# Kernel optimization log

Hardware: AMD Instinct MI355X
Metric: run time of the kernel (lower is better)

The kernel has to match this reference:

```python
"""Hybrid chunk-causal streaming-encoder trunk: 4 interleaved post-norm (DeepNorm) layers.

Layer i uses token mixer (i mod 2): 0 = multi-head latent attention (DeepSeek-V3 style,
low-rank compressed q and kv, decoupled rotary key shared across heads, block-causal
chunk mask); 1 = forgetting attention (FoX, data-dependent cumulative log-forget bias,
per-frame causal, no positional encoding). Every layer then applies a dense SwiGLU FFN.
Each sub-layer: h = x*(1+scale)+shift (adaLN from conditioning c), y = sublayer(h),
x <- LayerNorm(alpha*x + (1+gate)*y).

Inputs:  x (BATCH, SEQ, D_MODEL) f32, c (BATCH, D_MODEL) f32, positions (BATCH, SEQ) int32,
         plus per-layer parameters (stacked over layers of the same kind).
Output:  (BATCH, SEQ, D_MODEL)
"""
import jax, jax.numpy as jnp
from jax import lax

D_MODEL = 2048
BATCH = 4
SEQ = 2048
DEPTH = 4

CHUNK = 64
Q_BLOCK = 128
N_MIXERS = 2
N_MLA_LAYERS = (DEPTH + 1) // 2
N_FOX_LAYERS = DEPTH // 2

MLA_HEADS = 16
MLA_Q_LORA = 512
MLA_KV_LORA = 512
MLA_NOPE_DIM = 128
MLA_ROPE_DIM = 64
MLA_V_DIM = 128
ROPE_THETA = 10000.0

FOX_HEADS = 16
FOX_HEAD_DIM = D_MODEL // FOX_HEADS

D_FF = -(-8 * D_MODEL // (3 * 256)) * 256

DEEPNORM_ALPHA = (2 * DEPTH) ** 0.25
DEEPNORM_BETA = (8 * DEPTH) ** -0.25
LN_EPS = 1e-5
RMS_EPS = 1e-6


def _layer_norm(x, g, b):
    xf = x.astype(jnp.float32)
    mu = jnp.mean(xf, axis=-1, keepdims=True)
    var = jnp.mean(jnp.square(xf - mu), axis=-1, keepdims=True)
    y = (xf - mu) * lax.rsqrt(var + LN_EPS)
    return (y * g.astype(jnp.float32) + b.astype(jnp.float32)).astype(x.dtype)


def _rms_norm(x, g):
    xf = x.astype(jnp.float32)
    y = xf * lax.rsqrt(jnp.mean(jnp.square(xf), axis=-1, keepdims=True) + RMS_EPS)
    return (y * g.astype(jnp.float32)).astype(x.dtype)


def _rope_cos_sin(positions, dtype):
    inv_freq = ROPE_THETA ** (-jnp.arange(0, MLA_ROPE_DIM, 2, dtype=jnp.float32) / MLA_ROPE_DIM)
    ang = positions.astype(jnp.float32)[..., None] * inv_freq
    return jnp.cos(ang).astype(dtype), jnp.sin(ang).astype(dtype)


def _rope(x, cos, sin):
    x2 = x.reshape(*x.shape[:-1], MLA_ROPE_DIM // 2, 2)
    x0, x1 = x2[..., 0], x2[..., 1]
    out = jnp.stack([x0 * cos - x1 * sin, x0 * sin + x1 * cos], axis=-1)
    return out.reshape(x.shape)


def _mla(h, positions, w_down, q_norm, w_uq, kv_norm, w_uk, w_uv, w_o):
    """Multi-head latent attention with block-causal chunk mask. h: (B,S,D)."""
    B, S, _ = h.shape
    H = MLA_HEADS
    lat = h @ w_down
    q_lat, kv_lat, k_pe = jnp.split(lat, [MLA_Q_LORA, MLA_Q_LORA + MLA_KV_LORA], axis=-1)
    q = (_rms_norm(q_lat, q_norm) @ w_uq).reshape(B, S, H, MLA_NOPE_DIM + MLA_ROPE_DIM)
    q_nope, q_pe = q[..., :MLA_NOPE_DIM], q[..., MLA_NOPE_DIM:]
    cos, sin = _rope_cos_sin(positions, h.dtype)
    q_pe = _rope(q_pe, cos[:, :, None, :], sin[:, :, None, :])
    k_pe = _rope(k_pe, cos, sin)
    c_kv = _rms_norm(kv_lat, kv_norm)
    k_nope = (c_kv @ w_uk).reshape(B, S, H, MLA_NOPE_DIM)
    v = (c_kv @ w_uv).reshape(B, S, H, MLA_V_DIM)
    scale = (MLA_NOPE_DIM + MLA_ROPE_DIM) ** -0.5
    chunk_id = jnp.arange(S) // CHUNK
    outs = []
    for qs in range(0, S, Q_BLOCK):
        ke = qs + Q_BLOCK
        s = (jnp.einsum('bqhd,bkhd->bhqk', q_nope[:, qs:ke], k_nope[:, :ke])
             + jnp.einsum('bqhr,bkr->bhqk', q_pe[:, qs:ke], k_pe[:, :ke])).astype(jnp.float32) * scale
        mask = chunk_id[qs:ke, None] >= chunk_id[None, :ke]
        p = jax.nn.softmax(jnp.where(mask, s, -jnp.inf), axis=-1).astype(v.dtype)
        outs.append(jnp.einsum('bhqk,bkhd->bqhd', p, v[:, :ke]))
    o = jnp.concatenate(outs, axis=1).reshape(B, S, H * MLA_V_DIM)
    return o @ w_o


def _fox(h, w_in, b_f, w_o):
    """Forgetting attention: logits += sum_{s<j<=t} log sigmoid(w_f.x_j + b_f), per-frame causal."""
    B, S, D = h.shape
    H, Dh = FOX_HEADS, FOX_HEAD_DIM
    proj = h @ w_in
    q, k, v, f_logit = jnp.split(proj, [D, 2 * D, 3 * D], axis=-1)
    q = q.reshape(B, S, H, Dh)
    k = k.reshape(B, S, H, Dh)
    v = v.reshape(B, S, H, Dh)
    log_f = jax.nn.log_sigmoid((f_logit + b_f).astype(jnp.float32))
    cum = jnp.transpose(lax.cumsum(log_f, axis=1), (0, 2, 1))
    scale = Dh ** -0.5
    pos = jnp.arange(S)
    outs = []
    for qs in range(0, S, Q_BLOCK):
        ke = qs + Q_BLOCK
        s = jnp.einsum('bqhd,bkhd->bhqk', q[:, qs:ke], k[:, :ke]).astype(jnp.float32) * scale
        s = s + cum[:, :, qs:ke, None] - cum[:, :, None, :ke]
        mask = pos[qs:ke, None] >= pos[None, :ke]
        p = jax.nn.softmax(jnp.where(mask, s, -jnp.inf), axis=-1).astype(v.dtype)
        outs.append(jnp.einsum('bhqk,bkhd->bqhd', p, v[:, :ke]))
    o = jnp.concatenate(outs, axis=1).reshape(B, S, D)
    return o @ w_o


def _swiglu(h, w1, w3, w2):
    return (jax.nn.silu(h @ w1) * (h @ w3)) @ w2


def _dense(key, shape, fan_in, scale=1.0):
    return jax.random.normal(key, shape, jnp.float32) * (scale * fan_in ** -0.5)


def setup_inputs(seed: int = 0) -> dict:
    key = jax.random.key(seed)
    ks = jax.random.split(key, 32)
    D, L, NA, NB = D_MODEL, DEPTH, N_MLA_LAYERS, N_FOX_LAYERS
    HA, HB = MLA_HEADS, FOX_HEADS
    x = jax.random.normal(ks[0], (BATCH, SEQ, D), jnp.float32)
    c = jax.random.normal(ks[1], (BATCH, D), jnp.float32)
    offset = jax.random.randint(ks[2], (BATCH, 1), 0, 16, dtype=jnp.int32) * CHUNK
    positions = offset + jnp.arange(SEQ, dtype=jnp.int32)[None, :]

    ada_w = _dense(ks[3], (L, D, 6 * D), D, 0.5)
    ada_b = 0.01 * jax.random.normal(ks[4], (L, 6 * D), jnp.float32)
    ln1_g = 1.0 + 0.02 * jax.random.normal(ks[5], (L, D), jnp.float32)
    ln1_b = 0.02 * jax.random.normal(ks[6], (L, D), jnp.float32)
    ln2_g = 1.0 + 0.02 * jax.random.normal(ks[7], (L, D), jnp.float32)
    ln2_b = 0.02 * jax.random.normal(ks[8], (L, D), jnp.float32)
    ffn_w1 = _dense(ks[9], (L, D, D_FF), D)
    ffn_w3 = _dense(ks[10], (L, D, D_FF), D)
    ffn_w2 = _dense(ks[11], (L, D_FF, D), D_FF, DEEPNORM_BETA)

    mla_w_down = _dense(ks[12], (NA, D, MLA_Q_LORA + MLA_KV_LORA + MLA_ROPE_DIM), D)
    mla_q_norm = 1.0 + 0.02 * jax.random.normal(ks[13], (NA, MLA_Q_LORA), jnp.float32)
    mla_w_uq = _dense(ks[14], (NA, MLA_Q_LORA, HA * (MLA_NOPE_DIM + MLA_ROPE_DIM)), MLA_Q_LORA)
    mla_kv_norm = 1.0 + 0.02 * jax.random.normal(ks[15], (NA, MLA_KV_LORA), jnp.float32)
    mla_w_uk = _dense(ks[16], (NA, MLA_KV_LORA, HA * MLA_NOPE_DIM), MLA_KV_LORA)
    mla_w_uv = _dense(ks[17], (NA, MLA_KV_LORA, HA * MLA_V_DIM), MLA_KV_LORA, DEEPNORM_BETA)
    mla_w_o = _dense(ks[18], (NA, HA * MLA_V_DIM, D), HA * MLA_V_DIM, DEEPNORM_BETA)

    fox_wq = _dense(ks[19], (NB, D, D), D)
    fox_wk = _dense(ks[20], (NB, D, D), D)
    fox_wv = _dense(ks[21], (NB, D, D), D, DEEPNORM_BETA)
    fox_wf = _dense(ks[22], (NB, D, HB), D)
    fox_w_in = jnp.concatenate([fox_wq, fox_wk, fox_wv, fox_wf], axis=-1)
    fox_b_f = jax.random.uniform(ks[23], (NB, HB), jnp.float32, 1.0, 4.0)
    fox_w_o = _dense(ks[24], (NB, D, D), D, DEEPNORM_BETA)

    return {
        "x": x, "c": c, "positions": positions,
        "ada_w": ada_w, "ada_b": ada_b,
        "ln1_g": ln1_g, "ln1_b": ln1_b, "ln2_g": ln2_g, "ln2_b": ln2_b,
        "ffn_w1": ffn_w1, "ffn_w3": ffn_w3, "ffn_w2": ffn_w2,
        "mla_w_down": mla_w_down, "mla_q_norm": mla_q_norm, "mla_w_uq": mla_w_uq,
        "mla_kv_norm": mla_kv_norm, "mla_w_uk": mla_w_uk, "mla_w_uv": mla_w_uv, "mla_w_o": mla_w_o,
        "fox_w_in": fox_w_in, "fox_b_f": fox_b_f, "fox_w_o": fox_w_o,
    }


def reference(x, c, positions, ada_w, ada_b, ln1_g, ln1_b, ln2_g, ln2_b,
              ffn_w1, ffn_w3, ffn_w2,
              mla_w_down, mla_q_norm, mla_w_uq, mla_kv_norm, mla_w_uk, mla_w_uv, mla_w_o,
              fox_w_in, fox_b_f, fox_w_o):
    c_act = jax.nn.silu(c)
    for i in range(DEPTH):
        mod = c_act @ ada_w[i] + ada_b[i]
        sh_a, sc_a, g_a, sh_f, sc_f, g_f = [m[:, None, :] for m in jnp.split(mod, 6, axis=-1)]

        h = x * (1.0 + sc_a) + sh_a
        j = i // N_MIXERS
        if i % N_MIXERS == 0:
            y = _mla(h, positions, mla_w_down[j], mla_q_norm[j], mla_w_uq[j],
                     mla_kv_norm[j], mla_w_uk[j], mla_w_uv[j], mla_w_o[j])
        else:
            y = _fox(h, fox_w_in[j], fox_b_f[j], fox_w_o[j])
        x = _layer_norm(DEEPNORM_ALPHA * x + (1.0 + g_a) * y, ln1_g[i], ln1_b[i])

        h = x * (1.0 + sc_f) + sh_f
        y = _swiglu(h, ffn_w1[i], ffn_w3[i], ffn_w2[i])
        x = _layer_norm(DEEPNORM_ALPHA * x + (1.0 + g_f) * y, ln2_g[i], ln2_b[i])
    return x
```

## Files before the change

### kernel.hip

```cpp
#include <hip/hip_runtime.h>
#include <cstdio>
#include <cstdint>

#ifndef PROBE_DUP
#define PROBE_DUP 0
#endif
#ifndef MK_PER_PHASE
#define MK_PER_PHASE 0
#endif

#define LAS __attribute__((address_space(3)))
#define GAS __attribute__((address_space(1)))
typedef _Float16 h16;
typedef _Float16 f16x8 __attribute__((ext_vector_type(8)));
typedef _Float16 f16x2 __attribute__((ext_vector_type(2)));
typedef short s16x4 __attribute__((ext_vector_type(4)));
typedef float f32x2 __attribute__((ext_vector_type(2)));
typedef float f32x4 __attribute__((ext_vector_type(4)));
typedef float f32x16 __attribute__((ext_vector_type(16)));
typedef unsigned u32x2 __attribute__((ext_vector_type(2)));
typedef unsigned u32x4 __attribute__((ext_vector_type(4)));

constexpr int BATCH = 4, SEQ = 2048, M = BATCH * SEQ, D = 2048, NLAYER = 4, FF = 5632;
constexpr int NHEAD = 16, QL = 512, KVL = 512, ROPE_D = 64, NOPE = 128, VD = 128, QKD = NOPE + ROPE_D;
// ... 443 lines not shown
    constexpr int KROWB = Cfg<MODE>::KROWB, NQF = Cfg<MODE>::NQF, PQ = Cfg<MODE>::PQ, PK = Cfg<MODE>::PK, PV = Cfg<MODE>::PV;
    const int tid = opq_v((int)threadIdx.x), wid = __builtin_amdgcn_readfirstlane(tid >> 6), lane = tid & 63, r32 = lane & 31, hi = lane >> 5;
    const int sr = tid >> 4, sc = (tid & 15) * 8;
    const int kws = sr * KROWB + ((sc * 2) ^ ((sr & 7) << 4));
    const int kwp = (tid >> 3) * KROWB + ((256 + (tid & 7) * 16) ^ (((tid >> 3) & 7) << 4));
    lptr K_lds = lds + OFF_K; LAS float* bias_l = (LAS float*)(lds + OFF_BIAS);
    (void)kwp; (void)bias_l;
#pragma unroll
    for (int d0 = 0; d0 < NQF; ++d0) S.qr[d0] = ld8(cur.Q + (size_t)(wid * QBLK + r32) * PQ + d0 * 16 + hi * 8);
    AT_SLOAD(cur, 0); VMW(); AT_SWRITE_K(0);
    __syncthreads();
}
template <int MODE>
__device__ __forceinline__ void attn_block(const BlockRef& cur, const BlockRef& nxt, lptr lds, Seam<MODE>& S) {
    constexpr int KROWB = Cfg<MODE>::KROWB, NQF = Cfg<MODE>::NQF, PQ = Cfg<MODE>::PQ, PK = Cfg<MODE>::PK, PV = Cfg<MODE>::PV;
    const int tid = opq_v((int)threadIdx.x), wid = __builtin_amdgcn_readfirstlane(tid >> 6), lane = tid & 63, r32 = lane & 31, hi = lane >> 5;
    const int NT = cur.P0 / KVBLK + QB / KVBLK;
    const int qlo = cur.P0 + wid * QBLK;
    const int qeff = (MODE == 0) ? (qlo | 63) : qlo;
    const int qm = ((MODE == 0) ? (qlo | 63) : (qlo + r32)) - 4 * hi;
    lptr V_lds = lds + OFF_V; lptr K_lds = lds + OFF_K;
    LAS float* ws = (LAS float*)(lds + OFF_WS) + wid * 64; LAS float* li_l = ws; LAS float* al_l = ws + 32;
    LAS float* bias_l = (LAS float*)(lds + OFF_BIAS);
    float m_reg = -1e30f, l_reg = 0; f32x16 o[4] = {};
    const int sr = tid >> 4, sc = (tid & 15) * 8, vst0 = v_st(sr, sc), vst1 = v_st(32 + sr, sc);
    const int kws = sr * KROWB + ((sc * 2) ^ ((sr & 7) << 4));
    const int kwp = (tid >> 3) * KROWB + ((256 + (tid & 7) * 16) ^ (((tid >> 3) & 7) << 4));
    (void)kwp; (void)bias_l;
    const int vb0 = (int)(unsigned)(uintptr_t)V_lds + v_rd_base(lane);
#define RESC(a) do { if (__any((a) < 1.f)) { if (hi == 0) al_l[r32] = (a); asm volatile("s_waitcnt lgkmcnt(0)" ::: "memory");              \
                     _Pragma("unroll") for (int d_ = 0; d_ < 4; ++d_) _Pragma("unroll") for (int r = 0; r < 16; ++r) o[d_][r] *= al_l[crow(r, hi)]; } } while (0)
#define KBASE(t) ((t) * KVBLK)
#define BIASADD(P0_, P1_, KBUF) do { if constexpr (MODE == 1) { constexpr float C2 = LOG2E * Cfg<1>::SCALE; const LAS float* bb = bias_l + (KBUF) * 64 + 4 * hi;   \
        _Pragma("unroll") for (int g_ = 0; g_ < 4; ++g_) { const f32x4 ba = *(const LAS f32x4*)(bb + 8 * g_), bc = *(const LAS f32x4*)(bb + 32 + 8 * g_);          \
            _Pragma("unroll") for (int e_ = 0; e_ < 4; ++e_) { P0_[4 * g_ + e_] = fmaf(P0_[4 * g_ + e_], C2, ba[e_]); P1_[4 * g_ + e_] = fmaf(P1_[4 * g_ + e_], C2, bc[e_]); } } } } while (0)
#define MASKT(P0_, P1_, t) do { const int kb_ = KBASE(t); if (kb_ + KVBLK - 1 > qeff) mask_tile(P0_, P1_, qm - kb_); } while (0)
#define SEAM_K0() do { VMWN(NQF); AT_SWRITE_K(0); SBAR(); } while (0)
    f32x16 pA0, pA1, pB0, pB1; float mnA, mnB, alA, alB; f16x8 pa0, pa1, pa2, pa3;
    AT_SWRITE_V(0); SBAR();
    AT_SLOAD(cur, KBASE(1));
    SBAR(); qkt<MODE, 0>(pA0, pA1, K_lds, r32, hi, S.qr);
    BIASADD(pA0, pA1, 0); MASKT(pA0, pA1, 0); partialSM<MODE>(pA0, pA1, m_reg, mnA, alA);
    VMW(); AT_SWRITE(1);
    __syncthreads();
#define HALF_STEP(PX0, PX1, mnX, alX, PY0, PY1, alY, t, KB, VB, SB) do {                                                      \
        SBAR(); qkt<MODE, KB>(PX0, PX1, K_lds, r32, hi, S.qr);                                                                \
        finishSM(PY0, PY1, alY, l_reg, pa0, pa1, pa2, pa3); SBAR();                                                           \
        if ((t) + 1 < NT) { AT_SLOAD(cur, KBASE((t) + 1)); SBAR(); }                                                          \
        pv_tile<VB>(o, vb0, pa0, pa1, pa2, pa3); BIASADD(PX0, PX1, KB); MASKT(PX0, PX1, (t)); partialSM<MODE>(PX0, PX1, m_reg, mnX, alX);   \
        __syncthreads();                                                                                                      \
        if ((t) + 1 < NT) { VMW(); AT_SWRITE(SB); }                                                                           \
        RESC(alX); __syncthreads(); } while (0)
    for (int t = 1; t + 1 < NT; t += 2) {
        HALF_STEP(pB0, pB1, mnB, alB, pA0, pA1, alA, t, 1, 0, 0);
        HALF_STEP(pA0, pA1, mnA, alA, pB0, pB1, alB, t + 1, 0, 1, 1);
    }
    SBAR(); qkt<MODE, 1>(pB0, pB1, K_lds, r32, hi, S.qr); SBAR();
    AT_SLOAD(nxt, 0); SBAR();
#pragma unroll
    for (int d0 = 0; d0 < NQF; ++d0) S.qr[d0] = ld8(nxt.Q + (size_t)(wid * QBLK + r32) * PQ + d0 * 16 + hi * 8);
    SBAR();
    finishSM(pA0, pA1, alA, l_reg, pa0, pa1, pa2, pa3); SBAR();
    pv_tile<0>(o, vb0, pa0, pa1, pa2, pa3);
    BIASADD(pB0, pB1, 1); MASKT(pB0, pB1, NT - 1); partialSM<MODE>(pB0, pB1, m_reg, mnB, alB); __syncthreads(); RESC(alB);
    finishSM(pB0, pB1, alB, l_reg, pa0, pa1, pa2, pa3); SBAR(); pv_tile<1>(o, vb0, pa0, pa1, pa2, pa3);
    SBAR(); SEAM_K0();
    if (hi == 0) li_l[r32] = l_reg; asm volatile("s_waitcnt lgkmcnt(0)" ::: "memory");
    float rli[16];
#pragma unroll
    for (int r = 0; r < 16; ++r) rli[r] = __builtin_amdgcn_rcpf(li_l[crow(r, hi)]);
    h16* Ow = cur.O + (size_t)(wid * QBLK) * D;
#pragma unroll
    for (int r = 0; r < 16; ++r) { const int orow = crow(r, hi);
#pragma unroll
        for (int d0 = 0; d0 < 4; ++d0) { const float v = o[d0][r] * rli[r];
            const float vn = __shfl_xor(v, 1);
            if ((r32 & 1) == 0) *(unsigned*)(Ow + (size_t)orow * D + d0 * 32 + r32) = pkh(v, vn); } }
    __syncthreads();
#undef RESC
#undef KBASE
#undef BIASADD
#undef MASKT
#undef SEAM_K0
#undef HALF_STEP
}
template <int MODE>
__device__ __forceinline__ void attn_block_s(const BlockRef& cur, lptr lds) {
    constexpr int KROWB = Cfg<MODE>::KROWB, NQF = Cfg<MODE>::NQF, PQ = Cfg<MODE>::PQ, PK = Cfg<MODE>::PK, PV = Cfg<MODE>::PV;
    const int tid = opq_v((int)threadIdx.x), wid = __builtin_amdgcn_readfirstlane(tid >> 6), lane = tid & 63, r32 = lane & 31, hi = lane >> 5;
    const int NT = cur.P0 / KVBLK + QB / KVBLK;
    const int qlo = cur.P0 + wid * QBLK;
    const int qeff = (MODE == 0) ? (qlo | 63) : qlo;
    const int qm = ((MODE == 0) ? (qlo | 63) : (qlo + r32)) - 4 * hi;
    lptr V_lds = lds + OFF_V; lptr K_lds = lds + OFF_K;
    LAS float* ws = (LAS float*)(lds + OFF_WS) + wid * 64; LAS float* li_l = ws; LAS float* al_l = ws + 32;
    LAS float* bias_l = (LAS float*)(lds + OFF_BIAS);
    float m_reg = -1e30f, l_reg = 0; f32x16 o[4] = {};
    const int sr = tid >> 4, sc = (tid & 15) * 8, vst0 = v_st(sr, sc), vst1 = v_st(32 + sr, sc);
    const int kws = sr * KROWB + ((sc * 2) ^ ((sr & 15) << 4));
    const int kwp = (tid >> 3) * KROWB + 256 + (((tid & 7) * 16) ^ (((tid >> 3) & 15) << 4));
    (void)kwp; (void)bias_l;
    const int vb0 = (int)(unsigned)(uintptr_t)V_lds + v_rd_base(lane);
    unsigned kbv[8];
#pragma unroll
    for (int dd = 0; dd < 8; ++dd) kbv[dd] = (unsigned)(uintptr_t)K_lds + r32 * KROWB + (((dd * 16 + hi * 8) * 2) ^ ((r32 & 15) << 4));
    Seam<MODE> S;
#pragma unroll
    for (int d0 = 0; d0 < NQF; ++d0) S.qr[d0] = ld8(cur.Q + (size_t)(wid * QBLK + r32) * PQ + d0 * 16 + hi * 8);
    AT_SLOAD(cur, 0); VMW(); AT_SWRITE(0); SBAR();
    AT_SLOAD(cur, KVBLK);
    __syncthreads();
    f32x16 p0, p1; float mn, al; f16x8 pa0, pa1, pa2, pa3;
#define RESC(a) do { if (__any((a) < 1.f)) { if (hi == 0) al_l[r32] = (a); asm volatile("s_waitcnt lgkmcnt(0)" ::: "memory");              \
                     _Pragma("unroll") for (int d_ = 0; d_ < 4; ++d_) _Pragma("unroll") for (int r = 0; r < 16; ++r) o[d_][r] *= al_l[crow(r, hi)]; } } while (0)
#define BIASADD(P0_, P1_, KBUF) do { if constexpr (MODE == 1) { constexpr float C2 = LOG2E * Cfg<1>::SCALE; const LAS float* bb = bias_l + (KBUF) * 64 + 4 * hi;   \
        _Pragma("unroll") for (int g_ = 0; g_ < 4; ++g_) { const f32x4 ba = *(const LAS f32x4*)(bb + 8 * g_), bc = *(const LAS f32x4*)(bb + 32 + 8 * g_);          \
            _Pragma("unroll") for (int e_ = 0; e_ < 4; ++e_) { P0_[4 * g_ + e_] = fmaf(P0_[4 * g_ + e_], C2, ba[e_]); P1_[4 * g_ + e_] = fmaf(P1_[4 * g_ + e_], C2, bc[e_]); } } } } while (0)
#define STEP(t, BUF) do { SBAR(); qkt2<MODE, BUF>(p0, p1, kbv, S.qr);                                                \
        BIASADD(p0, p1, BUF); { const int kb_ = (t) * KVBLK; if (kb_ + KVBLK - 1 > qeff) mask_tile(p0, p1, qm - kb_); }           \
        partialSM<MODE>(p0, p1, m_reg, mn, al); finishSM(p0, p1, al, l_reg, pa0, pa1, pa2, pa3); RESC(al); SBAR();              \
        pv_tile<BUF>(o, vb0, pa0, pa1, pa2, pa3); SBAR();                                                                      \
        if ((t) + 1 < NT) { VMW(); AT_SWRITE((BUF) ^ 1); SBAR(); if ((t) + 2 < NT) AT_SLOAD(cur, ((t) + 2) * KVBLK); }            \
        __syncthreads(); } while (0)
    for (int t = 0; t < NT; t += 2) { STEP(t, 0); STEP(t + 1, 1); }
#undef STEP
#undef BIASADD
#undef RESC
    if (hi == 0) li_l[r32] = l_reg; asm volatile("s_waitcnt lgkmcnt(0)" ::: "memory");
    LAS h16* ost = (LAS h16*)(lds + wid * 8192);
#pragma unroll
    for (int r = 0; r < 16; ++r) { const float rl = __builtin_amdgcn_rcpf(li_l[crow(r, hi)]); const int orow = crow(r, hi);
#pragma unroll
        for (int d0 = 0; d0 < 4; ++d0) ost[orow * 128 + d0 * 32 + r32] = (h16)(o[d0][r] * rl); }
    asm volatile("s_waitcnt lgkmcnt(0)" ::: "memory");
    h16* Ow = cur.O + (size_t)(wid * QBLK) * D;
#pragma unroll
    for (int i = 0; i < 8; ++i) { const int row = (lane >> 4) + 4 * i, ch = lane & 15;
        *(u32x4*)(Ow + (size_t)row * D + ch * 8) = *(const LAS u32x4*)(ost + row * 128 + ch * 8); }
    __syncthreads();
}
#undef AT_SLOAD
#undef AT_SWRITE_K
#undef AT_SWRITE_V
#undef AT_SWRITE
#undef VMW
#undef VMWN

template <int MODE>
__device__ __forceinline__ BlockRef make_ref(int L, int pass, const h16* Qb, const h16* Kb, const h16* Vb, h16* Ob, const h16* KPb, const float* BIb) {
    constexpr int PQ = Cfg<MODE>::PQ, PK = Cfg<MODE>::PK, PV = Cfg<MODE>::PV, HD = (MODE == 0) ? QKD : 128;
    const int bh = L >> 2, x = L & 3, qb = pass ? (7 - x) : x, b = bh >> 4, h = bh & 15;
    BlockRef r;
    r.Q = Qb + ((size_t)b * SEQ + (size_t)qb * QB) * PQ + h * HD;
    r.K = Kb + (size_t)b * SEQ * PK + h * 128;
    r.V = Vb + (size_t)b * SEQ * PV + h * 128;
    r.O = Ob + ((size_t)b * SEQ + (size_t)qb * QB) * D + h * 128;
    r.KP = KPb + (size_t)b * SEQ * LATP;
    r.BI = BIb + (size_t)bh * SEQ;
    r.P0 = qb * QB;
    return r;
}
template <int MODE, bool PIPE>
__device__ __forceinline__ void attn_phase(lptr lds, int first, int stride, const h16* Qb, const h16* Kb, const h16* Vb, h16* Ob, const h16* KPb, const float* BIb) {
    constexpr int total = BATCH * NHEAD * 4;
    int L = first; if (L >= total) return;
    if constexpr (PIPE) {
        int pass = 0;
        BlockRef cur = make_ref<MODE>(L, 0, Qb, Kb, Vb, Ob, KPb, BIb);
        Seam<MODE> S;
        attn_prime<MODE>(cur, lds, S);
        for (;;) {
            const bool more_pass = pass == 0, more_item = L + stride < total, last = !more_pass && !more_item;
            int passn = pass + 1, Ln = L;
            if (!more_pass) { passn = 0; Ln = more_item ? L + stride : L; }
            const BlockRef nxt = last ? cur : make_ref<MODE>(Ln, passn, Qb, Kb, Vb, Ob, KPb, BIb);
            attn_block<MODE>(cur, nxt, lds, S);
            if (last) break;
            cur = nxt; pass = passn; L = Ln;
        }
    } else {
        for (; L < total; L += stride)
            for (int pass = 0; pass < 2; ++pass) { const BlockRef cur = make_ref<MODE>(L, pass, Qb, Kb, Vb, Ob, KPb, BIb); attn_block_s<MODE>(cur, lds); }
    }
}
}

typedef GAS unsigned gu32;
#define RLX_AGENT __ATOMIC_RELAXED, __HIP_MEMORY_SCOPE_AGENT
#define XB_TMO      128
#define XB_XCNT(j)  (256  + 64 * (j))
#define XB_XSUB(j)  (1280 + 64 * (j))
#define XB_XGEN(j)  (2304 + 64 * (j))
#define XB_TOP      3328
#define XB_TOPGEN   3392
#define XCD_BAR_WORDS 3456
#define XB_SPIN_CAP (1u << 18)
__device__ __forceinline__ unsigned xb_ld(unsigned* p)              { return __hip_atomic_load(p, __ATOMIC_RELAXED, __HIP_MEMORY_SCOPE_AGENT); }
__device__ __forceinline__ unsigned xb_add(unsigned* p, unsigned v) { return __hip_atomic_fetch_add(p, v, __ATOMIC_RELAXED, __HIP_MEMORY_SCOPE_AGENT); }
__device__ __forceinline__ unsigned xb_xcc_id() { return (unsigned)__builtin_amdgcn_s_getreg((3 << 11) | 20) & 0xFu; }
#define XB_SPIN(cond, bar) do { unsigned _sp = 0; while (cond) { __builtin_amdgcn_s_sleep(1); \
    if ((++_sp & 255u) == 0u) { if (xb_ld(&(bar)[XB_TMO])) break; if (_sp > XB_SPIN_CAP) { atomicAdd(&(bar)[XB_TMO], 1u); break; } } } } while (0)
struct XcdBarrier { unsigned* bar; unsigned x; volatile LAS unsigned* st; };
__device__ __forceinline__ XcdBarrier xcd_barrier_post(unsigned* bar, volatile LAS unsigned* st) {
    XcdBarrier b; b.bar = bar; b.x = xb_xcc_id(); b.st = st;
    if (threadIdx.x == 0) (void)xb_add(&bar[XB_XCNT(b.x)], 1u);
    return b;
}
__device__ __forceinline__ void xcd_barrier_complete(unsigned* bar, unsigned x, unsigned& nloc, unsigned& nx) {
    const unsigned G = gridDim.x * gridDim.y * gridDim.z;
    unsigned sum, cnt, mine, sp = 0u;
    for (;;) {
        sum = 0u; cnt = 0u; mine = 0u;
#pragma unroll
        for (unsigned j = 0; j < 16; ++j) { const unsigned c = xb_ld(&bar[XB_XCNT(j)]); sum += c; cnt += (c > 0u) ? 1u : 0u; mine = (j == x) ? c : mine; }
        if (sum == G) break;
        __builtin_amdgcn_s_sleep(1);
        if ((++sp & 255u) == 0u) { if (xb_ld(&bar[XB_TMO])) break; if (sp > XB_SPIN_CAP) { atomicAdd(&bar[XB_TMO], 1u); break; } }
    }
    nloc = mine > 0u ? mine : 1u; nx = cnt > 0u ? cnt : 1u;
}
__device__ __forceinline__ void xcd_barrier(const XcdBarrier& b) {
    asm volatile("s_waitcnt vmcnt(0)" ::: "memory");
    __syncthreads();
    if (threadIdx.x == 0) {
        unsigned* bar = b.bar;
        __builtin_amdgcn_s_waitcnt(0);
        unsigned nloc = b.st[0], nx = b.st[1];
        if (nloc == 0u) { xcd_barrier_complete(bar, b.x, nloc, nx); b.st[0] = nloc; b.st[1] = nx; }
        const unsigned old = xb_add(&bar[XB_XSUB(b.x)], 1u);
        const unsigned gen = old / nloc;
        if (old + 1u == (gen + 1u) * nloc) {
            __builtin_amdgcn_fence(__ATOMIC_RELEASE, "agent");
            asm volatile("s_waitcnt vmcnt(0)" ::: "memory");
            const unsigned og = xb_add(&bar[XB_TOP], 1u);
            const unsigned tg = og / nx;
            if (og + 1u == (tg + 1u) * nx) xb_add(&bar[XB_TOPGEN], 1u);
            else XB_SPIN(xb_ld(&bar[XB_TOPGEN]) == tg, bar);
            __builtin_amdgcn_fence(__ATOMIC_ACQUIRE, "agent");
            xb_add(&bar[XB_XGEN(b.x)], 1u);
            asm volatile("s_waitcnt vmcnt(0)" ::: "memory");
        } else {
            XB_SPIN(xb_ld(&bar[XB_XGEN(b.x)]) == gen, bar);
            __builtin_amdgcn_fence(__ATOMIC_ACQUIRE, "agent");
            asm volatile("s_waitcnt vmcnt(0)" ::: "memory");
        }
    }
    __syncthreads();
}

__device__ __forceinline__ float wave_sum(float v) {
#pragma unroll
    for (int o = 1; o < 64; o <<= 1) v += __shfl_xor(v, o);
    return v;
}
constexpr int CVT_SCR = 128 * 33 * 4;
__device__ __forceinline__ void cvt_item(const float* W, int K, int N, h16* WT, int rowmode, const float* kscale, LAS float* scr, int item, int lane) {
    const int nblk = (N + 31) / 32, kb = item / nblk, nb = item % nblk, k0 = 128 * kb, n0 = 32 * nb;
    const bool nok = (n0 + (lane & 31)) < N;
    const float* src = W + (size_t)(k0 + (lane >> 5)) * N + n0 + (lane & 31);
    float r[64];
#pragma unroll
    for (int i = 0; i < 64; ++i) r[i] = nok ? src[(size_t)(2 * i) * N] : 0.f;
#pragma unroll
    for (int i = 0; i < 64; ++i) scr[(2 * i + (lane >> 5)) * 33 + (lane & 31)] = r[i];
    LDS_WAIT(); asm volatile("" ::: "memory");
    const int c = lane & 15;
    const int drow0 = rowmode >= 0 ? rowmode + n0 : 256 * (n0 >> 7) + (rowmode == -2 ? 128 : 0) + (n0 & 127);
    f32x4 s0 = (f32x4){1.f, 1.f, 1.f, 1.f}, s1 = s0;
    if (kscale) { s0 = *(const f32x4*)(kscale + k0 + 8 * c); s1 = *(const f32x4*)(kscale + k0 + 8 * c + 4); }
#pragma unroll
    for (int j = 0; j < 8; ++j) { const int n = (lane >> 4) + 4 * j; const LAS float* s = scr + (8 * c) * 33 + n;
        u32x4 o; o.x = pkh(s[0 * 33] * s0[0], s[1 * 33] * s0[1]); o.y = pkh(s[2 * 33] * s0[2], s[3 * 33] * s0[3]); o.z = pkh(s[4 * 33] * s1[0], s[5 * 33] * s1[1]); o.w = pkh(s[6 * 33] * s1[2], s[7 * 33] * s1[3]);
        *(u32x4*)(WT + (size_t)(drow0 + n) * K + k0 + 8 * c) = o; }
    LDS_WAIT(); asm volatile("" ::: "memory");
}

__device__ __forceinline__ void fgate_rows(LAS unsigned char* lds, const h16* Hb, const h16* WfT, const float* bf, float* LOGF, int row0) {
    const int tid = opq_v((int)threadIdx.x), lane = tid & 63, wave = __builtin_amdgcn_readfirstlane(tid >> 6), fr = lane & 15, fq = lane >> 4;
    f32x4 acc0 = {0.f, 0.f, 0.f, 0.f}, acc1 = acc0;
    const h16* a0 = Hb + (size_t)(row0 + fr) * D + wave * 256 + 8 * fq; const h16* a1 = a0 + (size_t)16 * D;
    const h16* bp = WfT + (size_t)fr * D + wave * 256 + 8 * fq;
#pragma unroll
    for (int ks = 0; ks < 8; ++ks) { const f16x8 b = *(const f16x8*)(bp + 32 * ks), x0 = *(const f16x8*)(a0 + 32 * ks), x1 = *(const f16x8*)(a1 + 32 * ks);
        acc0 = __builtin_amdgcn_mfma_f32_16x16x32_f16(b, x0, acc0, 0, 0, 0); acc1 = __builtin_amdgcn_mfma_f32_16x16x32_f16(b, x1, acc1, 0, 0, 0); }
    LAS float* red = (LAS float*)lds;
    *(LAS f32x4*)(red + wave * 512 + fr * 16 + 4 * fq) = acc0; *(LAS f32x4*)(red + wave * 512 + (16 + fr) * 16 + 4 * fq) = acc1;
    __syncthreads();
    { float z = bf[tid & 15];
#pragma unroll
      for (int w = 0; w < 8; ++w) z += red[w * 512 + tid];
      LOGF[(size_t)(row0 + (tid >> 4)) * 16 + (tid & 15)] = fminf(z, 0.f) - log1pf(expf(-fabsf(z))); }
    __syncthreads();
}

struct Args {
    const float* x; const float* c; const int* pos; const float* ada_w; const float* ada_b;
    const float* ln1_g; const float* ln1_b; const float* ln2_g; const float* ln2_b;
    const float* w1; const float* w3; const float* w2;
    const float* w_down; const float* q_norm; const float* w_uq; const float* kv_norm; const float* w_uk; const float* w_uv; const float* mla_wo;
    const float* fox_win; const float* fox_bf; const float* fox_wo;
    float* out; unsigned char* ws; int ph_lo, ph_hi;
};

__device__ __forceinline__ void ln_phase(int gw, int NGW, int lane, const h16* V, float* Xo, float* ST, h16* Ho, const float* g, const float* bt, const float* modl, int sc_idx, int sh_idx) {
    for (int m = gw; m < M; m += NGW) {
        const f16x8* vr = (const f16x8*)(V + (size_t)m * D) + lane;
        float v[32]; float s = 0.f;
#pragma unroll
        for (int j = 0; j < 4; ++j) { const f16x8 t = vr[64 * j];
#pragma unroll
            for (int e = 0; e < 8; ++e) { v[8 * j + e] = (float)t[e]; s += v[8 * j + e]; } }
        const float mean = wave_sum(s) * (1.f / D); float s2 = 0.f;
#pragma unroll
        for (int i = 0; i < 32; ++i) { v[i] -= mean; s2 += v[i] * v[i]; }
        const float rstd = 1.f / sqrtf(wave_sum(s2) * (1.f / D) + LN_EPS);
        if (ST && lane == 0) { f32x2 ms = {mean, rstd}; *(f32x2*)(ST + (size_t)m * 2) = ms; }
        const int b = m >> 11;
#pragma unroll
        for (int j = 0; j < 4; ++j) { const int col = 8 * lane + 512 * j;
            const f32x4 g0 = *(const f32x4*)(g + col), g1 = *(const f32x4*)(g + col + 4), b0 = *(const f32x4*)(bt + col), b1 = *(const f32x4*)(bt + col + 4);
            f32x4 y0, y1;
#pragma unroll
            for (int e = 0; e < 4; ++e) { y0[e] = v[8 * j + e] * rstd * g0[e] + b0[e]; y1[e] = v[8 * j + 4 + e] * rstd * g1[e] + b1[e]; }
            if (Xo) { *(f32x4*)(Xo + (size_t)m * D + col) = y0; *(f32x4*)(Xo + (size_t)m * D + col + 4) = y1; }
            if (Ho) { const float* scp = modl + (size_t)b * MODW + sc_idx * D + col; const float* shp = modl + (size_t)b * MODW + sh_idx * D + col;
                const f32x4 h0 = y0 * (*(const f32x4*)scp + 1.0f) + *(const f32x4*)shp, h1 = y1 * (*(const f32x4*)(scp + 4) + 1.0f) + *(const f32x4*)(shp + 4);
                *(u32x4*)(Ho + (size_t)m * D + col) = pk8(h0, h1); } }
    }
}

constexpr int NPHASE = 3 + 8 * NLAYER;

__global__ void __launch_bounds__(NWAVES * 64, 2) trunk_fwd(Args args) {
    extern __shared__ __attribute__((aligned(16))) unsigned char lds_raw[];
    LAS unsigned char* lds = (LAS unsigned char*)lds_raw;
    volatile LAS unsigned* MISC = (volatile LAS unsigned*)(lds + MISC_OFF);
    const int G = gridDim.x; const int bx = blockIdx.x; const int vcu = (G % 8 == 0) ? (bx % 8) * (G / 8) + bx / 8 : bx;
    const int NGW = G * NWAVES;
#define SITE_IDS() const int tid = opq_v((int)threadIdx.x), lane = tid & 63, wave = __builtin_amdgcn_readfirstlane(tid >> 6), gw = vcu * NWAVES + wave; (void)lane; (void)gw
    unsigned char* ws = args.ws;
    unsigned* ctl = (unsigned*)(ws + WS_CTL);
    float* MOD = (float*)(ws + WS_MOD); float* SSP = (float*)(ws + WS_SSP); float* LOGF = (float*)(ws + WS_LOGF); float* BIAS = (float*)(ws + WS_BIAS);
    float* STATS = (float*)(ws + WS_STATS); float* ROPE = (float*)(ws + WS_ROPE); float* MODP = (float*)(ws + WS_MODP); h16* X = (h16*)(ws + WS_X);
    h16* Hb = (h16*)(ws + WS_H); h16* LAT = (h16*)(ws + WS_LAT); h16* Ob = (h16*)(ws + WS_O); h16* QKV = (h16*)(ws + WS_QKV); h16* HH = (h16*)(ws + WS_HH); h16* Wb = (h16*)(ws + WS_W);
    for (int u = threadIdx.x; u < (LDS_BYTES - LDSCTL_OFF) / 4; u += NWAVES * 64) ((LAS unsigned*)(lds + LDSCTL_OFF))[u] = 0u;
    __syncthreads();
    XcdBarrier bar; bar.bar = ctl + CW_BAR; bar.x = 0; bar.st = nullptr;
    if (!MK_PER_PHASE) bar = xcd_barrier_post(ctl + CW_BAR, MISC + 8);
    const int lo = args.ph_lo, hi = args.ph_hi;
#define IN(k) (lo <= (k) && (k) < hi)
#define NREP(K) ((PROBE_DUP == (K)) ? 2 : 1)
#define REP_FOR(K) _Pragma("unroll") for (int rep = 0; rep < NREP(K); ++rep)
#define REP_DUMMY(K) (NREP(K) == 2 && rep == 0)
#define REP_BAR(K) do { if (rep + 1 < NREP(K)) xcd_barrier(bar); } while (0)
    float* DUMX = (float*)(ws + WS_DUMX); h16* DUMH = (h16*)(ws + WS_DUMH); (void)DUMX; (void)DUMH;
#define SEAM(k) do { if (IN((k) + 1)) { if (MK_PER_PHASE) { } else xcd_barrier(bar); } } while (0)

    if (IN(0)) {
        REP_FOR(1) {
        SITE_IDS();
        LAS float* scr = (LAS float*)(lds + wave * CVT_SCR);
        int off = 0;
        for (int job = 0; job < 26; ++job) {
            int kind, idx; if (job < 14) { kind = job % 7; idx = job / 7; } else { kind = 7 + (job - 14) % 3; idx = (job - 14) / 3; }
            const float* src; int K, N, rowmode = 0; h16* dst; const float* ks = nullptr;
            h16* mla = Wb + W_MLA0 + (size_t)idx * W_MLA_SZ; h16* fox = Wb + W_FOX0 + (size_t)idx * W_FOX_SZ; h16* ffn = Wb + W_FFN0 + (size_t)idx * W_FFN_SZ;
            switch (kind) {
                case 0: src = args.w_down + (size_t)idx * D * LATN; K = D; N = LATN; dst = mla; break;
                case 1: src = args.w_uq + (size_t)idx * QL * QN; K = QL; N = QN; dst = mla + W_DOWN_SZ; ks = args.q_norm + idx * QL; break;
                case 2: src = args.w_uk + (size_t)idx * KVL * (NHEAD * NOPE); K = KVL; N = NHEAD * NOPE; dst = mla + W_DOWN_SZ; rowmode = QN; ks = args.kv_norm + idx * KVL; break;
                case 3: src = args.w_uv + (size_t)idx * KVL * (NHEAD * VD); K = KVL; N = NHEAD * VD; dst = mla + W_DOWN_SZ; rowmode = QN + NHEAD * NOPE; ks = args.kv_norm + idx * KVL; break;
                case 4: src = args.mla_wo + (size_t)idx * D * D; K = D; N = D; dst = mla + W_DOWN_SZ + W_UP_SZ; break;
                case 5: src = args.fox_win + (size_t)idx * D * PROJN; K = D; N = PROJN; dst = fox; break;
                case 6: src = args.fox_wo + (size_t)idx * D * D; K = D; N = D; dst = fox + W_IN_SZ; break;
                case 7: src = args.w1 + (size_t)idx * D * FF; K = D; N = FF; dst = ffn; rowmode = -1; break;
                case 8: src = args.w3 + (size_t)idx * D * FF; K = D; N = FF; dst = ffn; rowmode = -2; break;
                default: src = args.w2 + (size_t)idx * FF * D; K = FF; N = D; dst = ffn + W_13_SZ; break;
            }
            const int nitems = (K / 128) * ((N + 31) / 32);
            int first = gw - off; if (first < 0) first += NGW;
            for (int it = first; it < nitems; it += NGW) cvt_item(src, K, N, dst, rowmode, ks, scr, it, lane);
            off = (off + nitems) % NGW;
        }
        {
            const int gt = vcu * (NWAVES * 64) + tid, NT = G * NWAVES * 64;
            constexpr int ZD = (LATP - LATN) * D / 8, ZI = (PROJNP - 6176) * D / 8;
            for (int i = gt; i < 2 * (ZD + ZI); i += NT) {
                const int j = i / (ZD + ZI), r = i % (ZD + ZI);
                h16* p = (r < ZD) ? Wb + W_MLA0 + (size_t)j * W_MLA_SZ + (size_t)LATN * D + (size_t)r * 8
                                  : Wb + W_FOX0 + (size_t)j * W_FOX_SZ + (size_t)6176 * D + (size_t)(r - ZD) * 8;
                *(u32x4*)p = (u32x4){0u, 0u, 0u, 0u};
            }
        }
        __syncthreads();
        {
            LAS float* cact = (LAS float*)lds;
            LAS f32x4* red = (LAS f32x4*)(lds + 4096);
            for (int u = vcu; u < NLAYER * 12 * 16; u += G) {
                const int l = u / 192, r = u % 192, cb = r / 16, kc = r % 16;
                { const int b = tid >> 7, kk = tid & 127; const float cv = args.c[b * D + kc * 128 + kk]; cact[b * 128 + kk] = cv / (1.0f + __expf(-cv)); }
                __syncthreads();
                const int cg = tid & 255, ks = tid >> 8;
                const float* wp = args.ada_w + ((size_t)l * D + kc * 128 + ks * 64) * MODW + cb * 1024 + 4 * cg;
                f32x4 a0 = {0.f, 0.f, 0.f, 0.f}, a1 = a0, a2 = a0, a3 = a0;
#pragma unroll 8
                for (int kk = 0; kk < 64; ++kk) { const f32x4 w = *(const f32x4*)(wp + (size_t)kk * MODW); const int ki = ks * 64 + kk;
                    a0 += w * cact[ki]; a1 += w * cact[128 + ki]; a2 += w * cact[256 + ki]; a3 += w * cact[384 + ki]; }
                if (ks == 1) { red[cg * 4 + 0] = a0; red[cg * 4 + 1] = a1; red[cg * 4 + 2] = a2; red[cg * 4 + 3] = a3; }
                __syncthreads();
                if (ks == 0) { a0 += red[cg * 4 + 0]; a1 += red[cg * 4 + 1]; a2 += red[cg * 4 + 2]; a3 += red[cg * 4 + 3];
                    float* op = MODP + (((size_t)kc * NLAYER + l) * BATCH) * MODW + cb * 1024 + 4 * cg;
                    *(f32x4*)(op) = a0; *(f32x4*)(op + MODW) = a1; *(f32x4*)(op + 2 * MODW) = a2; *(f32x4*)(op + 3 * MODW) = a3; }
                __syncthreads();
            }
        }
        {
            LAS float* invf = (LAS float*)(lds + 65536);
            if (tid < 32) invf[tid] = (float)exp(-(double)tid * (9.210340371976184 / 32.0));
            __syncthreads();
            const int gt = vcu * (NWAVES * 64) + tid, NT = G * NWAVES * 64;
            for (int e = gt; e < M * 32; e += NT) { const int m = e >> 5, i = e & 31;
                const float ang = (float)args.pos[m] * invf[i];
                const double rev = (double)ang * 0.15915494309189535; const float fr = (float)(rev - rint(rev));
                f32x2 cs; cs[0] = __builtin_amdgcn_cosf(fr); cs[1] = __builtin_amdgcn_sinf(fr);
                *(f32x2*)(ROPE + (size_t)e * 2) = cs; }
            __syncthreads();
        }
        REP_BAR(1); }
        SEAM(0);
    }
    if (IN(1)) {
        SITE_IDS();
        const int gt = vcu * (NWAVES * 64) + tid, NT = G * NWAVES * 64;
        for (int e = gt; e < NLAYER * BATCH * MODW; e += NT) { const int l = e / (BATCH * MODW), n = e % MODW;
            float s = args.ada_b[l * MODW + n];
#pragma unroll
            for (int kc = 0; kc < 16; ++kc) s += MODP[(size_t)kc * NLAYER * BATCH * MODW + e];
            MOD[e] = s; }
        SEAM(1);
    }
    if (IN(2)) {
        SITE_IDS();
        for (int m = gw; m < M; m += NGW) { const int b = m >> 11;
#pragma unroll
            for (int j = 0; j < 8; ++j) { const int col = 4 * lane + 256 * j;
                const f32x4 xv = *(const f32x4*)(args.x + (size_t)m * D + col);
                const f32x4 sc = *(const f32x4*)(MOD + (size_t)b * MODW + 1 * D + col), sh = *(const f32x4*)(MOD + (size_t)b * MODW + 0 * D + col);
                const f32x4 hv = xv * (sc + 1.0f) + sh; u32x2 w; w.x = pkh(hv[0], hv[1]); w.y = pkh(hv[2], hv[3]);
                *(u32x2*)(Hb + (size_t)m * D + col) = w; } }
        SEAM(2);
    }

    for (int l_ = 0; l_ < NLAYER; ++l_) {
        const int l = opq_s(l_);
        const int pb = 3 + 8 * l, j = l >> 1;
        const float* modl = MOD + (size_t)l * BATCH * MODW;
        h16* W13 = Wb + W_FFN0 + (size_t)l * W_FFN_SZ; h16* W2 = W13 + W_13_SZ;
        if ((l & 1) == 0) {
            h16* Wd = Wb + W_MLA0 + (size_t)j * W_MLA_SZ; h16* Wu = Wd + W_DOWN_SZ; h16* Wo = Wu + W_UP_SZ;
            h16* Qb = QKV; h16* KVb = QKV + (size_t)M * QN;
            if (IN(pb + 0)) {
                REP_FOR(2) {
                pg8::Gemm g{Hb, Wd, M, LATP, D, D, 1 << 30, 0}; pg8::StaticOrder S; S.init(M, LATP, G, bx);
                pg8::EpiDown E{LAT, SSP, ROPE};
                pg8::gemm_phase<pg8::EpiDown, pg8::StaticOrder, true, true>(lds, g, S, E);
                REP_BAR(2); }
                SEAM(pb + 0);
            }
            if (IN(pb + 1)) {
                REP_FOR(3) {
                pg8::Gemm g{LAT, Wu, M, UPN, QL, LATP, 12, QL}; pg8::StaticOrder S; S.init(M, UPN, G, bx);
                pg8::EpiUp E{Qb, KVb, SSP, ROPE};
                pg8::gemm_phase<pg8::EpiUp, pg8::StaticOrder, true, true>(lds, g, S, E);
                REP_BAR(3); }
                SEAM(pb + 1);
            }
            if (IN(pb + 2)) {
                REP_FOR(4) {
                att::attn_phase<0, false>((att::lptr)lds, vcu, G, Qb, KVb, KVb + NHEAD * NOPE, Ob, LAT + QL + KVL, BIAS);
                REP_BAR(4); }
                SEAM(pb + 2);
            }
            if (IN(pb + 3)) {
                REP_FOR(5) {
                pg8::Gemm g{Ob, Wo, M, D, D, D, 1 << 30, 0}; pg8::StaticOrder S; S.init(M, D, G, bx);
                pg8::EpiRes E{(l == 0) ? args.x : nullptr, X, REP_DUMMY(5) ? DUMH : X, modl + 2 * D, STATS, args.ln2_g + (l - 1) * D, args.ln2_b + (l - 1) * D};
                pg8::gemm_phase<pg8::EpiRes, pg8::StaticOrder, true, true>(lds, g, S, E);
                REP_BAR(5); }
                SEAM(pb + 3);
            }
        } else {
            h16* Wi = Wb + W_FOX0 + (size_t)j * W_FOX_SZ; h16* Wo = Wi + W_IN_SZ;
            if (IN(pb + 0)) {
                REP_FOR(6) {
                pg8::Gemm g{Hb, Wi, M, PROJP, D, D, 1 << 30, 0}; pg8::StaticOrder S; S.init(M, PROJP, G, bx);
                pg8::EpiProj E{QKV};
                pg8::gemm_phase<pg8::EpiProj, pg8::StaticOrder, true, true>(lds, g, S, E);
                for (int rb = vcu; rb < M / 32; rb += G) fgate_rows(lds, Hb, Wi + (size_t)PROJP * D, args.fox_bf + j * NHEAD, LOGF, rb * 32);
                REP_BAR(6); }
                SEAM(pb + 0);
            }
            if (IN(pb + 1)) {
                SITE_IDS();
                LAS float* wsum = (LAS float*)lds;
                for (int u = bx; u < BATCH * NHEAD; u += G) { const int b = u >> 4, h = u & 15;
                    float v[4];
#pragma unroll
                    for (int q = 0; q < 4; ++q) v[q] = LOGF[((size_t)b * SEQ + 4 * tid + q) * 16 + h];
                    v[1] += v[0]; v[2] += v[1]; v[3] += v[2];
                    float inc = v[3];
#pragma unroll
                    for (int d = 1; d < 64; d <<= 1) { const float t = __shfl_up(inc, d); if (lane >= d) inc += t; }
                    if (lane == 63) wsum[wave] = inc;
                    __syncthreads();
                    float base = inc - v[3];
                    for (int w = 0; w < wave; ++w) base += wsum[w];
                    f32x4 o; o[0] = -(base + v[0]) * LOG2E; o[1] = -(base + v[1]) * LOG2E; o[2] = -(base + v[2]) * LOG2E; o[3] = -(base + v[3]) * LOG2E;
                    *(f32x4*)(BIAS + (size_t)u * SEQ + 4 * tid) = o;
                    __syncthreads(); }
                SEAM(pb + 1);
            }
            if (IN(pb + 2)) {
                REP_FOR(7) {
                att::attn_phase<1, false>((att::lptr)lds, vcu, G, QKV, QKV + D, QKV + 2 * D, Ob, LAT, BIAS);
                REP_BAR(7); }
                SEAM(pb + 2);
            }
            if (IN(pb + 3)) {
                REP_FOR(5) {
                pg8::Gemm g{Ob, Wo, M, D, D, D, 1 << 30, 0}; pg8::StaticOrder S; S.init(M, D, G, bx);
                pg8::EpiRes E{(l == 0) ? args.x : nullptr, X, REP_DUMMY(5) ? DUMH : X, modl + 2 * D, STATS, args.ln2_g + (l - 1) * D, args.ln2_b + (l - 1) * D};
                pg8::gemm_phase<pg8::EpiRes, pg8::StaticOrder, true, true>(lds, g, S, E);
                REP_BAR(5); }
                SEAM(pb + 3);
            }
        }
        if (IN(pb + 4)) {
            REP_FOR(8) {
            SITE_IDS();
            ln_phase(gw, NGW, lane, X, nullptr, REP_DUMMY(8) ? DUMX : STATS, REP_DUMMY(8) ? DUMH : Hb, args.ln1_g + l * D, args.ln1_b + l * D, modl, 4, 3);
            REP_BAR(8); }
            SEAM(pb + 4);
        }
        if (IN(pb + 5)) {
            REP_FOR(9) {
            pg8::Gemm g{Hb, W13, M, 2 * FF, D, D, 1 << 30, 0}; pg8::StaticOrder S; S.init(M, 2 * FF, G, bx);
            pg8::EpiSwiglu E{HH};
            pg8::gemm_phase<pg8::EpiSwiglu, pg8::StaticOrder, true, true>(lds, g, S, E);
            REP_BAR(9); }
            SEAM(pb + 5);
        }
        if (IN(pb + 6)) {
            REP_FOR(10) {
            pg8::Gemm g{HH, W2, M, D, FF, FF, 1 << 30, 0}; pg8::StaticOrder S; S.init(M, D, G, bx);
            pg8::EpiRes E{nullptr, X, REP_DUMMY(10) ? DUMH : X, modl + 5 * D, STATS, args.ln1_g + l * D, args.ln1_b + l * D};
            pg8::gemm_phase<pg8::EpiRes, pg8::StaticOrder, true, true>(lds, g, S, E);
            REP_BAR(10); }
            SEAM(pb + 6);
        }
        if (IN(pb + 7)) {
            REP_FOR(8) {
            SITE_IDS();
            if (l + 1 < NLAYER) ln_phase(gw, NGW, lane, X, nullptr, REP_DUMMY(8) ? DUMX : STATS, REP_DUMMY(8) ? DUMH : Hb, args.ln2_g + l * D, args.ln2_b + l * D, modl + (size_t)BATCH * MODW, 1, 0);
            else ln_phase(gw, NGW, lane, X, REP_DUMMY(8) ? DUMX : args.out, nullptr, nullptr, args.ln2_g + l * D, args.ln2_b + l * D, modl, 1, 0);
            REP_BAR(8); }
            SEAM(pb + 7);
        }
    }
#undef IN
#undef SEAM
#undef NREP
#undef REP_FOR
#undef REP_DUMMY
#undef REP_BAR
}

extern "C" void kernel_launch(void* const* d_in, const int* in_sizes, int n_in, void* d_out, int out_size, void* d_ws, size_t ws_size, hipStream_t stream) {
    static int grid = 0;
    if (grid == 0) {
        if (n_in != 22 || in_sizes[0] != M * D || out_size != M * D || ws_size < WS_END) {
            fprintf(stderr, "kernel_launch: shape/workspace mismatch (n_in %d, in0 %d, out %d, ws %zu, need %zu); nothing launched\n", n_in, n_in > 0 ? in_sizes[0] : -1, out_size, ws_size, (size_t)WS_END); grid = -1; return; }
        int dev = 0, cus = 0, per_cu = 0;
        if (hipGetDevice(&dev) != hipSuccess || hipDeviceGetAttribute(&cus, hipDeviceAttributeMultiprocessorCount, dev) != hipSuccess) { grid = -1; return; }
        if (hipFuncSetAttribute((const void*)trunk_fwd, hipFuncAttributeMaxDynamicSharedMemorySize, LDS_BYTES) != hipSuccess) { fprintf(stderr, "kernel_launch: hipFuncSetAttribute failed\n"); grid = -1; return; }
        if (hipOccupancyMaxActiveBlocksPerMultiprocessor(&per_cu, (const void*)trunk_fwd, NWAVES * 64, LDS_BYTES) != hipSuccess || per_cu < 1)
            fprintf(stderr, "kernel_launch: note: occupancy query reports %d workgroups per CU\n", per_cu);
        (void)hipGetLastError();
        grid = cus;
    }
    if (grid < 0) return;
    if (hipMemsetAsync((char*)d_ws + WS_CTL, 0, CTL_ZERO_BYTES, stream) != hipSuccess) return;
    Args a{};
    a.x = (const float*)d_in[0]; a.c = (const float*)d_in[1]; a.pos = (const int*)d_in[2]; a.ada_w = (const float*)d_in[3]; a.ada_b = (const float*)d_in[4];
    a.ln1_g = (const float*)d_in[5]; a.ln1_b = (const float*)d_in[6]; a.ln2_g = (const float*)d_in[7]; a.ln2_b = (const float*)d_in[8];
    a.w1 = (const float*)d_in[9]; a.w3 = (const float*)d_in[10]; a.w2 = (const float*)d_in[11];
    a.w_down = (const float*)d_in[12]; a.q_norm = (const float*)d_in[13]; a.w_uq = (const float*)d_in[14]; a.kv_norm = (const float*)d_in[15];
    a.w_uk = (const float*)d_in[16]; a.w_uv = (const float*)d_in[17]; a.mla_wo = (const float*)d_in[18];
    a.fox_win = (const float*)d_in[19]; a.fox_bf = (const float*)d_in[20]; a.fox_wo = (const float*)d_in[21];
    a.out = (float*)d_out; a.ws = (unsigned char*)d_ws;
#if MK_PER_PHASE
    for (int p = 0; p < NPHASE; ++p) { a.ph_lo = p; a.ph_hi = p + 1; hipLaunchKernelGGL(trunk_fwd, dim3(grid), dim3(NWAVES * 64), LDS_BYTES, stream, a); }
#else
    a.ph_lo = 0; a.ph_hi = NPHASE;
    hipLaunchKernelGGL(trunk_fwd, dim3(grid), dim3(NWAVES * 64), LDS_BYTES, stream, a);
#endif
    const hipError_t le = hipPeekAtLastError();
    if (le != hipSuccess) fprintf(stderr, "kernel_launch: launch failed: %s\n", hipGetErrorName(le));
}
```

Baseline: 4.026 ms.

## Defer later layers' weight conversion into idle blocks during GEMM phases

```diff
diff --git a/kernel.hip b/kernel.hip
--- a/kernel.hip
+++ b/kernel.hip
@@ -769,6 +769,43 @@
     float* out; unsigned char* ws; int ph_lo, ph_hi;
 };
 
+constexpr int CVT_T_MLA = 10912, CVT_T_FOX = 12560;
+constexpr int CVT_P0E_ODD = 1060, CVT_AE_ODD = 5960;
+constexpr int CVT_P0E_2 = 4400;
+__device__ __forceinline__ bool cvt_job(const Args& args, h16* Wb, int tl, int k, const float*& src, int& K, int& N, h16*& dst, int& rowmode, const float*& ks) {
+    const int j = tl >> 1; int kind;
+    if ((tl & 1) == 0) { if (k > 7) return false; kind = k < 5 ? k : k + 2; }
+    else { if (k > 4) return false; kind = k < 2 ? 5 + k : k + 5; }
+    const int idx = kind < 7 ? j : tl;
+    h16* mla = Wb + W_MLA0 + (size_t)idx * W_MLA_SZ; h16* fox = Wb + W_FOX0 + (size_t)idx * W_FOX_SZ; h16* ffn = Wb + W_FFN0 + (size_t)idx * W_FFN_SZ;
+    rowmode = 0; ks = nullptr;
+    switch (kind) {
+        case 0: src = args.w_down + (size_t)idx * D * LATN; K = D; N = LATN; dst = mla; break;
+        case 1: src = args.w_uq + (size_t)idx * QL * QN; K = QL; N = QN; dst = mla + W_DOWN_SZ; ks = args.q_norm + idx * QL; break;
+        case 2: src = args.w_uk + (size_t)idx * KVL * (NHEAD * NOPE); K = KVL; N = NHEAD * NOPE; dst = mla + W_DOWN_SZ; rowmode = QN; ks = args.kv_norm + idx * KVL; break;
+        case 3: src = args.w_uv + (size_t)idx * KVL * (NHEAD * VD); K = KVL; N = NHEAD * VD; dst = mla + W_DOWN_SZ; rowmode = QN + NHEAD * NOPE; ks = args.kv_norm + idx * KVL; break;
+        case 4: src = args.mla_wo + (size_t)idx * D * D; K = D; N = D; dst = mla + W_DOWN_SZ + W_UP_SZ; break;
+        case 5: src = args.fox_win + (size_t)idx * D * PROJN; K = D; N = PROJN; dst = fox; break;
+        case 6: src = args.fox_wo + (size_t)idx * D * D; K = D; N = D; dst = fox + W_IN_SZ; break;
+        case 7: src = args.w1 + (size_t)idx * D * FF; K = D; N = FF; dst = ffn; rowmode = -1; break;
+        case 8: src = args.w3 + (size_t)idx * D * FF; K = D; N = FF; dst = ffn; rowmode = -2; break;
+        default: src = args.w2 + (size_t)idx * FF * D; K = FF; N = D; dst = ffn + W_13_SZ; break;
+    }
+    return true;
+}
+__device__ __forceinline__ void convert_span(const Args& args, h16* Wb, int tl, int lo, int hi, int worker, int nworkers, LAS float* scr, int lane) {
+    int base = 0;
+    for (int k = 0; k < 8; ++k) {
+        const float* src; int K, N, rowmode; h16* dst; const float* ks;
+        if (!cvt_job(args, Wb, tl, k, src, K, N, dst, rowmode, ks)) break;
+        const int n = (K / 128) * ((N + 31) / 32);
+        const int a = lo > base ? lo : base, b = hi < base + n ? hi : base + n;
+        if (a < b) { int g = lo + worker; if (g < a) g += ((a - g + nworkers - 1) / nworkers) * nworkers;
+            for (; g < b; g += nworkers) cvt_item(src, K, N, dst, rowmode, ks, scr, g - base, lane); }
+        base += n;
+    }
+}
+
 __device__ __forceinline__ void ln_phase(int gw, int NGW, int lane, const h16* V, float* Xo, float* ST, h16* Ho, const float* g, const float* bt, const float* modl, int sc_idx, int sh_idx) {
     for (int m = gw; m < M; m += NGW) {
         const f16x8* vr = (const f16x8*)(V + (size_t)m * D) + lane;
@@ -804,6 +841,7 @@
     volatile LAS unsigned* MISC = (volatile LAS unsigned*)(lds + MISC_OFF);
     const int G = gridDim.x; const int bx = blockIdx.x; const int vcu = (G % 8 == 0) ? (bx % 8) * (G / 8) + bx / 8 : bx;
     const int NGW = G * NWAVES;
+    const bool BGCVT = (G == 256);
 #define SITE_IDS() const int tid = opq_v((int)threadIdx.x), lane = tid & 63, wave = __builtin_amdgcn_readfirstlane(tid >> 6), gw = vcu * NWAVES + wave; (void)lane; (void)gw
     unsigned char* ws = args.ws;
     unsigned* ctl = (unsigned*)(ws + WS_CTL);
@@ -827,28 +865,10 @@
         REP_FOR(1) {
         SITE_IDS();
         LAS float* scr = (LAS float*)(lds + wave * CVT_SCR);
-        int off = 0;
-        for (int job = 0; job < 26; ++job) {
-            int kind, idx; if (job < 14) { kind = job % 7; idx = job / 7; } else { kind = 7 + (job - 14) % 3; idx = (job - 14) / 3; }
-            const float* src; int K, N, rowmode = 0; h16* dst; const float* ks = nullptr;
-            h16* mla = Wb + W_MLA0 + (size_t)idx * W_MLA_SZ; h16* fox = Wb + W_FOX0 + (size_t)idx * W_FOX_SZ; h16* ffn = Wb + W_FFN0 + (size_t)idx * W_FFN_SZ;
-            switch (kind) {
-                case 0: src = args.w_down + (size_t)idx * D * LATN; K = D; N = LATN; dst = mla; break;
-                case 1: src = args.w_uq + (size_t)idx * QL * QN; K = QL; N = QN; dst = mla + W_DOWN_SZ; ks = args.q_norm + idx * QL; break;
-                case 2: src = args.w_uk + (size_t)idx * KVL * (NHEAD * NOPE); K = KVL; N = NHEAD * NOPE; dst = mla + W_DOWN_SZ; rowmode = QN; ks = args.kv_norm + idx * KVL; break;
-                case 3: src = args.w_uv + (size_t)idx * KVL * (NHEAD * VD); K = KVL; N = NHEAD * VD; dst = mla + W_DOWN_SZ; rowmode = QN + NHEAD * NOPE; ks = args.kv_norm + idx * KVL; break;
-                case 4: src = args.mla_wo + (size_t)idx * D * D; K = D; N = D; dst = mla + W_DOWN_SZ + W_UP_SZ; break;
-                case 5: src = args.fox_win + (size_t)idx * D * PROJN; K = D; N = PROJN; dst = fox; break;
-                case 6: src = args.fox_wo + (size_t)idx * D * D; K = D; N = D; dst = fox + W_IN_SZ; break;
-                case 7: src = args.w1 + (size_t)idx * D * FF; K = D; N = FF; dst = ffn; rowmode = -1; break;
-                case 8: src = args.w3 + (size_t)idx * D * FF; K = D; N = FF; dst = ffn; rowmode = -2; break;
-                default: src = args.w2 + (size_t)idx * FF * D; K = FF; N = D; dst = ffn + W_13_SZ; break;
-            }
-            const int nitems = (K / 128) * ((N + 31) / 32);
-            int first = gw - off; if (first < 0) first += NGW;
-            for (int it = first; it < nitems; it += NGW) cvt_item(src, K, N, dst, rowmode, ks, scr, it, lane);
-            off = (off + nitems) % NGW;
-        }
+        convert_span(args, Wb, 0, 0, CVT_T_MLA, gw, NGW, scr, lane);
+        convert_span(args, Wb, 1, 0, BGCVT ? CVT_P0E_ODD : CVT_T_FOX, gw, NGW, scr, lane);
+        convert_span(args, Wb, 2, 0, BGCVT ? CVT_P0E_2 : CVT_T_MLA, gw, NGW, scr, lane);
+        convert_span(args, Wb, 3, 0, BGCVT ? CVT_P0E_ODD : CVT_T_FOX, gw, NGW, scr, lane);
         {
             const int gt = vcu * (NWAVES * 64) + tid, NT = G * NWAVES * 64;
             constexpr int ZD = (LATP - LATN) * D / 8, ZI = (PROJNP - 6176) * D / 8;
@@ -931,6 +951,7 @@
                 pg8::Gemm g{Hb, Wd, M, LATP, D, D, 1 << 30, 0}; pg8::StaticOrder S; S.init(M, LATP, G, bx);
                 pg8::EpiDown E{LAT, SSP, ROPE};
                 pg8::gemm_phase<pg8::EpiDown, pg8::StaticOrder, true, true>(lds, g, S, E);
+                if (BGCVT && bx >= 160) { SITE_IDS(); convert_span(args, Wb, l + 1, CVT_P0E_ODD, CVT_AE_ODD, (bx - 160) * NWAVES + wave, (G - 160) * NWAVES, (LAS float*)(lds + wave * CVT_SCR), lane); }
                 REP_BAR(2); }
                 SEAM(pb + 0);
             }
@@ -1014,6 +1035,8 @@
             pg8::Gemm g{Hb, W13, M, 2 * FF, D, D, 1 << 30, 0}; pg8::StaticOrder S; S.init(M, 2 * FF, G, bx);
             pg8::EpiSwiglu E{HH};
             pg8::gemm_phase<pg8::EpiSwiglu, pg8::StaticOrder, true, true>(lds, g, S, E);
+            if (BGCVT && bx >= 128 && l + 1 < NLAYER) { SITE_IDS(); const bool odd = ((l + 1) & 1) != 0;
+                convert_span(args, Wb, l + 1, odd ? CVT_AE_ODD : CVT_P0E_2, odd ? CVT_T_FOX : CVT_T_MLA, (bx - 128) * NWAVES + wave, (G - 128) * NWAVES, (LAS float*)(lds + wave * CVT_SCR), lane); }
             REP_BAR(9); }
             SEAM(pb + 5);
         }
```

Measured after the change: 4.026 ms, median of 2. Within noise of the previous version (+0.0%).
